# Optimization experiments

Measured on AMD Instinct MI355X. Metric: run time of the kernel, lower is better.

Reference implementation:

```python
"""Hybrid bidirectional encoder layer (parallel head groups, Hymba-style).

Per layer (sandwich RMSNorm around every sub-layer, Conformer macaron FFNs):
  x = x + 0.5 * post1(SwiGLU_1(pre1(x)))
  h = pre_mix(x); z = h @ w_in           (one combined input projection)
     z -> [pool channels | q | k | v]
     mixer A: multi-scale centred pooling (windows 2,4,8,16), minus token,
              per-group linear map, per-channel scale      -> (B,S,POOL_DIM)
     mixer B: dilated sliding-window attention, 3 head groups with
              (window, dilation) = (128,1),(512,4),(2048,16), ALiBi bias,
              group outputs weighted by their softmax denominators
                                                            -> (B,S,ATTN_DIM)
  x = x + post_mix(concat(A, B) @ w_out)
  x = x + 0.5 * post2(SwiGLU_2(pre2(x)))
Input x: (BATCH, SEQ, D_MODEL) float32; output: (BATCH, SEQ, D_MODEL).
All per-layer weights carry a leading DEPTH axis.
"""
import math
import jax, jax.numpy as jnp
from jax import lax
import numpy as np

D_MODEL = 1024
BATCH = 8
SEQ = 8192
DEPTH = 1

HEAD_DIM = 64
POOL_WINDOWS = (2, 4, 8, 16)
POOL_GROUP_DIM = D_MODEL // 16
POOL_DIM = len(POOL_WINDOWS) * POOL_GROUP_DIM
ATTN_GROUPS = ((128, 1), (512, 4), (2048, 16))
N_ATTN_HEADS = (D_MODEL - POOL_DIM) // HEAD_DIM
HEADS_PER_GROUP = N_ATTN_HEADS // len(ATTN_GROUPS)
ATTN_DIM = N_ATTN_HEADS * HEAD_DIM
D_MIX = POOL_DIM + ATTN_DIM
D_IN = POOL_DIM + 3 * ATTN_DIM
D_FF = 64 * int(math.ceil(8 * D_MODEL / (3 * 64)))
RMS_EPS = 1e-6


def alibi_slopes():
    s = np.array([2.0 ** (-8.0 * (i + 1) / N_ATTN_HEADS) for i in range(N_ATTN_HEADS)], np.float32)
    return jnp.asarray(s)


def rmsnorm(x, g):
    xf = x.astype(jnp.float32)
    y = xf * lax.rsqrt(jnp.mean(xf * xf, axis=-1, keepdims=True) + RMS_EPS)
    return (y * g.astype(jnp.float32)).astype(x.dtype)


def swiglu(h, w_gate, w_up, w_down):
    return (jax.nn.silu(h @ w_gate) * (h @ w_up)) @ w_down


def pool_mixer(u, w_lin, scale):
    """u: (B,S,POOL_DIM). Centred mean over [t - w/2, t + w/2) (boundary-clipped,
    divided by actual count) minus the token, per-group linear, per-channel scale."""
    B, S, _ = u.shape
    G = len(POOL_WINDOWS)
    uf = u.astype(jnp.float32).reshape(B, S, G, POOL_GROUP_DIM)
    csum = jnp.concatenate([jnp.zeros((B, 1, G, POOL_GROUP_DIM), jnp.float32),
                            jnp.cumsum(uf, axis=1)], axis=1)
    t = jnp.arange(S)
    outs = []
    for g, w in enumerate(POOL_WINDOWS):
        lo = jnp.clip(t - w // 2, 0, S)
        hi = jnp.clip(t - w // 2 + w, 0, S)
        cg = csum[:, :, g]
        win_sum = jnp.take(cg, hi, axis=1) - jnp.take(cg, lo, axis=1)
        mean = win_sum / (hi - lo).astype(jnp.float32)[None, :, None]
        outs.append(mean - uf[:, :, g])
    y = jnp.stack(outs, axis=2).astype(u.dtype)
    y = jnp.einsum('bsgc,gce->bsge', y, w_lin)
    return y.reshape(B, S, POOL_DIM) * scale


def dilated_window_attention(q, k, v, window, dilation, slopes):
    """q,k,v: (B,S,H,Dh). Each query t attends to t + j*dilation for
    |j| <= (window/2)/dilation (both sides, plus itself), keys gathered by stride
    via the residue-class reshape; banded blocks of size n_side. ALiBi bias
    -m_h * |t - s|. Returns normalised output (B,S,H,Dh) and log-denominator (B,S,H)."""
    B, S, H, Dh = q.shape
    n_side = (window // 2) // dilation
    blk = n_side
    L = S // dilation
    nb = -(-L // blk)
    Lp = nb * blk

    def to_sub(a):
        return a.reshape(B, L, dilation, H, Dh).transpose(0, 2, 1, 3, 4).reshape(B * dilation, L, H, Dh)

    def windows(a):
        a = jnp.pad(to_sub(a), ((0, 0), (blk, Lp - L + blk), (0, 0), (0, 0)))
        a = a.reshape(-1, nb + 2, blk, H, Dh)
        return jnp.concatenate([a[:, :-2], a[:, 1:-1], a[:, 2:]], axis=2)

    qs = jnp.pad(to_sub(q), ((0, 0), (0, Lp - L), (0, 0), (0, 0))).reshape(-1, nb, blk, H, Dh)
    kw, vw = windows(k), windows(v)

    rel = jnp.arange(3 * blk)[None, :] - blk - jnp.arange(blk)[:, None]
    key_idx = (jnp.arange(nb)[:, None] - 1) * blk + jnp.arange(3 * blk)[None, :]
    valid = (jnp.abs(rel) <= n_side)[None] & ((key_idx >= 0) & (key_idx < L))[:, None, :]
    dist = (jnp.abs(rel) * dilation).astype(jnp.float32)
    bias = -slopes.astype(jnp.float32)[:, None, None] * dist[None]

    s = jnp.einsum('znqhd,znkhd->znhqk', qs, kw).astype(jnp.float32) * (Dh ** -0.5)
    s = jnp.where(valid[None, :, None], s + bias[None, None], -jnp.inf)
    m = jnp.max(s, axis=-1, keepdims=True)
    p = jnp.exp(s - m)
    den = jnp.sum(p, axis=-1)
    o = jnp.einsum('znhqk,znkhd->znqhd', p, vw.astype(jnp.float32))
    den_t = jnp.swapaxes(den, 2, 3)
    o = o / den_t[..., None]
    lse = jnp.swapaxes(m[..., 0], 2, 3) + jnp.log(den_t)

    def from_sub(a):
        a = a.reshape((B, dilation, Lp) + a.shape[3:])[:, :, :L]
        a = jnp.swapaxes(a, 1, 2)
        return a.reshape((B, S) + a.shape[3:])

    return from_sub(o), from_sub(lse)


def attention_mixer(q, k, v):
    """q,k,v: (B,S,N_ATTN_HEADS,HEAD_DIM) -> (B,S,ATTN_DIM)."""
    B, S = q.shape[:2]
    slopes = alibi_slopes()
    outs, lses = [], []
    for gi, (window, dilation) in enumerate(ATTN_GROUPS):
        hs = slice(gi * HEADS_PER_GROUP, (gi + 1) * HEADS_PER_GROUP)
        o, lse = dilated_window_attention(q[:, :, hs], k[:, :, hs], v[:, :, hs],
                                          window, dilation, slopes[hs])
        outs.append(o)
        lses.append(lse)
    alpha = jax.nn.softmax(jnp.stack(lses, axis=0), axis=0)
    o = jnp.concatenate([outs[g] * alpha[g][..., None] for g in range(len(ATTN_GROUPS))], axis=2)
    return o.reshape(B, S, ATTN_DIM).astype(q.dtype)


def setup_inputs(seed: int = 0) -> dict:
    key = jax.random.key(seed)
    ks = jax.random.split(key, 20)
    f32 = jnp.float32

    def nrm(k, shape, fan_in):
        return jax.random.normal(k, shape, f32) * (fan_in ** -0.5)

    def gain(k, n):
        return 1.0 + 0.02 * jax.random.normal(k, (DEPTH, n), f32)

    return {
        "x": jax.random.normal(ks[0], (BATCH, SEQ, D_MODEL), f32),
        "g_ffn1_pre": gain(ks[1], D_MODEL),
        "w1_gate": nrm(ks[2], (DEPTH, D_MODEL, D_FF), D_MODEL),
        "w1_up": nrm(ks[3], (DEPTH, D_MODEL, D_FF), D_MODEL),
        "w1_down": nrm(ks[4], (DEPTH, D_FF, D_MODEL), D_FF),
        "g_ffn1_post": gain(ks[5], D_MODEL),
        "g_mix_pre": gain(ks[6], D_MODEL),
        "w_in": nrm(ks[7], (DEPTH, D_MODEL, D_IN), D_MODEL),
        "w_pool_lin": nrm(ks[8], (DEPTH, len(POOL_WINDOWS), POOL_GROUP_DIM, POOL_GROUP_DIM), POOL_GROUP_DIM),
        "pool_scale": gain(ks[9], POOL_DIM),
        "w_out": nrm(ks[10], (DEPTH, D_MIX, D_MODEL), D_MIX),
        "g_mix_post": gain(ks[11], D_MODEL),
        "g_ffn2_pre": gain(ks[12], D_MODEL),
        "w2_gate": nrm(ks[13], (DEPTH, D_MODEL, D_FF), D_MODEL),
        "w2_up": nrm(ks[14], (DEPTH, D_MODEL, D_FF), D_MODEL),
        "w2_down": nrm(ks[15], (DEPTH, D_FF, D_MODEL), D_FF),
        "g_ffn2_post": gain(ks[16], D_MODEL),
    }


def reference(x, g_ffn1_pre, w1_gate, w1_up, w1_down, g_ffn1_post, g_mix_pre, w_in,
              w_pool_lin, pool_scale, w_out, g_mix_post, g_ffn2_pre, w2_gate, w2_up,
              w2_down, g_ffn2_post):
    B, S, _ = x.shape
    for l in range(DEPTH):
        x = x + 0.5 * rmsnorm(swiglu(rmsnorm(x, g_ffn1_pre[l]), w1_gate[l], w1_up[l], w1_down[l]),
                              g_ffn1_post[l])
        h = rmsnorm(x, g_mix_pre[l])
        z = h @ w_in[l]
        u = z[..., :POOL_DIM]
        qkv = z[..., POOL_DIM:].reshape(B, S, 3, N_ATTN_HEADS, HEAD_DIM)
        a_pool = pool_mixer(u, w_pool_lin[l], pool_scale[l])
        a_attn = attention_mixer(qkv[:, :, 0], qkv[:, :, 1], qkv[:, :, 2])
        mix = jnp.concatenate([a_pool.astype(x.dtype), a_attn.astype(x.dtype)], axis=-1) @ w_out[l]
        x = x + rmsnorm(mix, g_mix_post[l])
        x = x + 0.5 * rmsnorm(swiglu(rmsnorm(x, g_ffn2_pre[l]), w2_gate[l], w2_up[l], w2_down[l]),
                              g_ffn2_post[l])
    return x
```

## Files before the change

kernel.hip:

```cpp
#include <hip/hip_runtime.h>
#include <hip/hip_cooperative_groups.h>
#include <cstdio>
#include <cstdint>
namespace cg = cooperative_groups;

#define LAS __attribute__((address_space(3)))
typedef unsigned short bf16_t;
typedef short bf16x8 __attribute__((ext_vector_type(8)));
typedef short s16x4 __attribute__((ext_vector_type(4)));
typedef float f32x4 __attribute__((ext_vector_type(4)));
typedef float f32x2 __attribute__((ext_vector_type(2)));
typedef unsigned u32x4 __attribute__((ext_vector_type(4)));
typedef unsigned u32x2 __attribute__((ext_vector_type(2)));
typedef __bf16 bf16v2 __attribute__((ext_vector_type(2)));

constexpr int BATCH = 8, SEQ = 8192, DM = 1024, MROWS = BATCH * SEQ;
constexpr int DFF = 2752, DFFP = 2816;
constexpr int NGU = 2 * DFFP;
constexpr int DIN = 2560, NHEAD = 12;
constexpr int QOFF = 256, KOFF_Z = 1024, VOFF_Z = 1792;
constexpr float RMS_EPS = 1e-6f;

constexpr size_t MiB = 1u << 20;
constexpr size_t WS_WGU1 = 0, WS_WD1 = 12 * MiB, WS_WIN = 18 * MiB, WS_WOUT = 24 * MiB, WS_WGU2 = 26 * MiB, WS_WD2 = 38 * MiB, WS_WLT = 44 * MiB;
constexpr size_t WS_CTL = 48 * MiB, CTL_BYTES = 16384;
constexpr size_t WS_LSE = 45 * MiB;
constexpr size_t WS_H = 64 * MiB;
constexpr size_t WS_Y = 192 * MiB;
constexpr size_t WS_A = 320 * MiB;
constexpr size_t WS_XB = 672 * MiB;
constexpr size_t WS_END = 800 * MiB;
static_assert((size_t)NGU * DM * 2 <= 12 * MiB && (size_t)DM * DFFP * 2 <= 6 * MiB && (size_t)DIN * DM * 2 <= 6 * MiB, "weight map");

__device__ __forceinline__ unsigned pk_bf16(float lo, float hi) { f32x2 v = {lo, hi}; bf16v2 c = __builtin_convertvector(v, bf16v2); return __builtin_bit_cast(unsigned, c); }
__device__ __forceinline__ float bf_lo(unsigned u) { return __uint_as_float(u << 16); }
__device__ __forceinline__ float bf_hi(unsigned u) { return __uint_as_float(u & 0xffff0000u); }
__device__ __forceinline__ float wave_sum(float v) {
#pragma unroll
    for (int o = 1; o < 64; o <<= 1) v += __shfl_xor(v, o);
    return v;
}

namespace pg8 {
constexpr int BM = 256, BK = 64, HALF = 128, HTB = HALF * BK * 2, STAGE_BYTES = 8 * HTB, NXCD = 8, WGM = 8;
__host__ __device__ __forceinline__ int lds_byte(int r, int c) { const int st = (r >> 4) * 2 + (c >> 5), rr = r & 15, cc = c & 31, ob = rr * 64 + cc * 2; return st * 1024 + (ob ^ (((ob >> 9) & 1) << 5)); }
__host__ __device__ __forceinline__ void stage_rc(int b, int& R, int& C) { const int st = b / 1024, sb = b % 1024, swz = sb ^ (((sb >> 9) & 1) << 5); R = (st >> 1) * 16 + swz / 64; C = (st & 1) * 32 + (swz % 64) / 2; }
__host__ __device__ __forceinline__ int perm32(int rho) { const int n = rho >> 4, i = rho & 15; return 8 * (i >> 2) + 4 * n + (i & 3); }

struct Unit { int pm, pn; };
struct Gemm { const bf16_t* A; const bf16_t* Bt; int M, N, K; };

struct StaticOrder {
    int nM, nN, nwg, G, c;
    __host__ __device__ void init(int M, int N, int G_, int c_) { nM = M / BM; nN = N / BM; nwg = nM * nN; G = G_; c = c_; }
    __host__ __device__ bool next(int i, Unit& u) const {
        const long L = (long)i * G + c; if (L >= nwg) return false;
        int wgid = (int)L; { const int q = nwg / NXCD, r = nwg % NXCD, xcd = wgid % NXCD, off = wgid / NXCD; wgid = (xcd < r ? xcd * (q + 1) : r * (q + 1) + (xcd - r) * q) + off; }
        const int nig = WGM * nN, gid = wgid / nig, fm = gid * WGM, gsz = (nM - fm) < WGM ? (nM - fm) : WGM;
        u.pm = fm + ((wgid % nig) % gsz); u.pn = (wgid % nig) / gsz; return true;
    }
    __device__ __forceinline__ void a_ready(const Unit&) const {}
    __device__ __forceinline__ void done(const Unit&) const {}
};

constexpr int EPI_PITCH = 144, EPI_WAVE_BYTES = 16 * EPI_PITCH;
struct EpiBf16 {
    static constexpr bool PERM = true, AFTER_DRAIN = false;
    bf16_t* O; int ldc;
    __device__ __forceinline__ void operator()(const f32x4 (&acc)[2][2][4][2], const Unit& u, int wr, int wc, int fr, int fq, LAS unsigned char* stg) const {
        const int lane = fr + 16 * fq, r4 = lane >> 2, c4 = lane & 3;
        bf16_t* base = O + (size_t)(u.pm * BM + wr * 64 + r4) * ldc + u.pn * BM + wc * 32 + c4 * 8;
        LAS unsigned char* wp = stg + fr * EPI_PITCH + fq * 16; const LAS unsigned char* rp = stg + r4 * EPI_PITCH + c4 * 16;
#pragma unroll
        for (int ai = 0; ai < 2; ++ai)
#pragma unroll
            for (int m = 0; m < 4; ++m) {
#pragma unroll
                for (int bj = 0; bj < 2; ++bj) { const f32x4 v0 = acc[ai][bj][m][0], v1 = acc[ai][bj][m][1];
                    u32x4 w; w.x = pk_bf16(v0[0], v0[1]); w.y = pk_bf16(v0[2], v0[3]); w.z = pk_bf16(v1[0], v1[1]); w.w = pk_bf16(v1[2], v1[3]);
                    *(LAS u32x4*)(wp + bj * 64) = w; }
                bf16_t* rowp = base + (size_t)(ai * HALF + m * 16) * ldc;
#pragma unroll
                for (int bj = 0; bj < 2; ++bj) { const u32x4 v = *(const LAS u32x4*)(rp + bj * 64); *(u32x4*)(rowp + bj * HALF) = v; }
            }
    }
};
__device__ __forceinline__ unsigned silu_mul_pk(float g0, float g1, float u0, float u1) {
    const f32x2 g = {g0, g1}, u = {u0, u1}; const f32x2 t = g * -1.44269504089f;
    f32x2 e; e.x = __builtin_amdgcn_exp2f(t.x); e.y = __builtin_amdgcn_exp2f(t.y);
    const f32x2 d = e + 1.0f; f32x2 r; r.x = __builtin_amdgcn_rcpf(d.x); r.y = __builtin_amdgcn_rcpf(d.y);
    const f32x2 o = (g * u) * r; return pk_bf16(o.x, o.y); }
struct EpiSwiGLU {
    static constexpr bool PERM = true, AFTER_DRAIN = false;
    bf16_t* O; int ldc;
    __device__ __forceinline__ void operator()(const f32x4 (&acc)[2][2][4][2], const Unit& u, int wr, int wc, int fr, int fq, LAS unsigned char* stg) const {
        const int lane = fr + 16 * fq, r4 = lane >> 2, c4 = lane & 3;
        bf16_t* base = O + (size_t)(u.pm * BM + wr * 64 + r4) * ldc + u.pn * HALF + wc * 32 + c4 * 8;
// ... 154 lines not shown
};

__device__ __forceinline__ XcdBarrier xcd_barrier_post(unsigned* bar, volatile LAS unsigned* st) {
    XcdBarrier b; b.bar = bar; b.x = xb_xcc_id(); b.st = st;
    if (threadIdx.x == 0) (void)xb_add(&bar[XB_XCNT(b.x)], 1u);
    return b;
}
__device__ __forceinline__ void xcd_barrier_complete(unsigned* bar, unsigned x, unsigned& nloc, unsigned& nx) {
    const unsigned G = gridDim.x * gridDim.y * gridDim.z;
    unsigned sum, cnt, mine, sp = 0u;
    for (;;) {
        sum = 0u; cnt = 0u; mine = 0u;
#pragma unroll
        for (unsigned j = 0; j < 16; ++j) { const unsigned c = xb_ld(&bar[XB_XCNT(j)]); sum += c; cnt += (c > 0u) ? 1u : 0u; mine = (j == x) ? c : mine; }
        if (sum == G) break;
        __builtin_amdgcn_s_sleep(1);
        if ((++sp & 255u) == 0u) { if (xb_ld(&bar[XB_TMO])) break; if (sp > XB_SPIN_CAP) { atomicAdd(&bar[XB_TMO], 1u); break; } }
    }
    nloc = mine > 0u ? mine : 1u; nx = cnt > 0u ? cnt : 1u;
}

__device__ __forceinline__ void xcd_barrier(const XcdBarrier& b) {
    asm volatile("s_waitcnt vmcnt(0)" ::: "memory");
    __syncthreads();
    if (threadIdx.x == 0) {
        unsigned* bar = b.bar;
        __builtin_amdgcn_s_waitcnt(0);
        unsigned nloc = b.st[0], nx = b.st[1];
        if (nloc == 0u) { xcd_barrier_complete(bar, b.x, nloc, nx); b.st[0] = nloc; b.st[1] = nx; }
        const unsigned old = xb_add(&bar[XB_XSUB(b.x)], 1u);
        const unsigned gen = old / nloc;
        if (old + 1u == (gen + 1u) * nloc) {
            __builtin_amdgcn_fence(__ATOMIC_RELEASE, "agent");
            asm volatile("s_waitcnt vmcnt(0)" ::: "memory");
            const unsigned og = xb_add(&bar[XB_TOP], 1u);
            const unsigned tg = og / nx;
            if (og + 1u == (tg + 1u) * nx) xb_add(&bar[XB_TOPGEN], 1u);
            else XB_SPIN(xb_ld(&bar[XB_TOPGEN]) == tg, bar);
            __builtin_amdgcn_fence(__ATOMIC_ACQUIRE, "agent");
            xb_add(&bar[XB_XGEN(b.x)], 1u);
            asm volatile("s_waitcnt vmcnt(0)" ::: "memory");
        } else {
            XB_SPIN(xb_ld(&bar[XB_XGEN(b.x)]) == gen, bar);
            __builtin_amdgcn_fence(__ATOMIC_ACQUIRE, "agent");
            asm volatile("s_waitcnt vmcnt(0)" ::: "memory");
        }
    }
    __syncthreads();
}

constexpr int NWAVES = 8, NTHREADS = NWAVES * 64;
constexpr int RING_BYTES = 131072, BARST_OFF = RING_BYTES + 8 * pg8::EPI_WAVE_BYTES, LDS_BYTES = BARST_OFF + 64;

__device__ __forceinline__ void transpose_item(const float* W, int N, bf16_t* WT, int ldt, int k0, int n0, int drow0, LAS float* scr, int lane) {
    float wv[32];
#pragma unroll
    for (int i = 0; i < 32; ++i) { const int kk = 2 * i + (lane >> 5); wv[i] = W[(size_t)(k0 + kk) * N + n0 + (lane & 31)]; }
#pragma unroll
    for (int i = 0; i < 32; ++i) { const int kk = 2 * i + (lane >> 5); scr[kk * 33 + (lane & 31)] = wv[i]; }
    asm volatile("s_waitcnt lgkmcnt(0)" ::: "memory");
    const int c = lane & 7;
#pragma unroll
    for (int j = 0; j < 4; ++j) { const int n = (lane >> 3) + 8 * j; const LAS float* s = scr + (8 * c) * 33 + n;
        u32x4 o; o.x = pk_bf16(s[0 * 33], s[1 * 33]); o.y = pk_bf16(s[2 * 33], s[3 * 33]); o.z = pk_bf16(s[4 * 33], s[5 * 33]); o.w = pk_bf16(s[6 * 33], s[7 * 33]);
        *(u32x4*)(WT + (size_t)(drow0 + n) * ldt + k0 + 8 * c) = o; }
    asm volatile("s_waitcnt lgkmcnt(0)" ::: "memory");
}

struct Args { const float* in[17]; float* out; unsigned char* ws; int ph_lo, ph_hi; };

__device__ __forceinline__ void p0_weights(const Args& a, LAS unsigned char* lds, int gw, int NGW, int wave, int lane, int gtid, int NGT) {
    LAS float* scr = (LAS float*)(lds + wave * 16384);
    unsigned char* ws = a.ws;
    constexpr int I_G = (DM / 64) * (DFF / 32);
    constexpr int I_D = (DFF / 64) * (DM / 32);
    constexpr int I_IN = (DM / 64) * (DIN / 32);
    constexpr int I_OUT = (DM / 64) * (DM / 32);
    constexpr int NITEMS = 2 * (2 * I_G + I_D) + I_IN + I_OUT;
    for (int it = gw; it < NITEMS; it += NGW) {
        int r = it;
        bool done = false;
#pragma unroll
        for (int f = 0; f < 2; ++f) {
            if (done) break;
            const float* Wg = a.in[f ? 13 : 2]; const float* Wu = a.in[f ? 14 : 3]; const float* Wd = a.in[f ? 15 : 4];
            bf16_t* WGU = (bf16_t*)(ws + (f ? WS_WGU2 : WS_WGU1)); bf16_t* WD = (bf16_t*)(ws + (f ? WS_WD2 : WS_WD1));
            if (r < 2 * I_G) { const int up = r >= I_G; const int q = up ? r - I_G : r; const int nblk = DFF / 32, kb = q / nblk, nb = q % nblk, n0 = nb * 32;
                transpose_item(up ? Wu : Wg, DFF, WGU, DM, kb * 64, n0, 256 * (n0 >> 7) + (n0 & 127) + (up ? 128 : 0), scr, lane); done = true; break; }
            r -= 2 * I_G;
            if (r < I_D) { const int nblk = DM / 32, kb = r / nblk, nb = r % nblk; transpose_item(Wd, DM, WD, DFFP, kb * 64, nb * 32, nb * 32, scr, lane); done = true; break; }
            r -= I_D;
        }
        if (done) continue;
        if (r < I_IN) { const int nblk = DIN / 32, kb = r / nblk, nb = r % nblk; transpose_item(a.in[7], DIN, (bf16_t*)(ws + WS_WIN), DM, kb * 64, nb * 32, nb * 32, scr, lane); continue; }
        r -= I_IN;
        { const int nblk = DM / 32, kb = r / nblk, nb = r % nblk; transpose_item(a.in[10], DM, (bf16_t*)(ws + WS_WOUT), DM, kb * 64, nb * 32, nb * 32, scr, lane); }
    }
    for (int f = 0; f < 2; ++f) {
        u32x4* WGU = (u32x4*)(ws + (f ? WS_WGU2 : WS_WGU1)); u32x4* WD = (u32x4*)(ws + (f ? WS_WD2 : WS_WD1));
        for (int i = gtid; i < 128 * 128; i += NGT) { const int pr = i >> 7, c = i & 127; const int row = 256 * 21 + (pr < 64 ? 64 + pr : 128 + pr); WGU[(size_t)row * (DM / 8) + c] = (u32x4){0u, 0u, 0u, 0u}; }
        for (int i = gtid; i < 1024 * 8; i += NGT) { const int row = i >> 3, c = i & 7; WD[(size_t)row * (DFFP / 8) + (DFF / 8) + c] = (u32x4){0u, 0u, 0u, 0u}; }
    }
    { bf16_t* wlt = (bf16_t*)(ws + WS_WLT); const float* wl = a.in[8];
      for (int i = gtid; i < 4 * 64 * 64; i += NGT) { const int g = i >> 12, e = (i >> 6) & 63, c = i & 63; wlt[i] = (bf16_t)(pk_bf16(wl[g * 4096 + c * 64 + e], 0.f) & 0xffffu); } }
}

template <bool XIN_BF, bool HAS_Y, int XOUT, bool WRITE_H>
__device__ __forceinline__ void norm_pass(const void* xin_, const bf16_t* y, const float* gpost, float coef, void* xout_, const float* gnext, bf16_t* hout, int gw, int NGW, int lane) {
    f32x4 gp[4], gn[4];
#pragma unroll
    for (int j = 0; j < 4; ++j) { gp[j] = HAS_Y ? *(const f32x4*)(gpost + 4 * lane + 256 * j) : (f32x4){0.f, 0.f, 0.f, 0.f}; gn[j] = WRITE_H ? *(const f32x4*)(gnext + 4 * lane + 256 * j) : (f32x4){0.f, 0.f, 0.f, 0.f}; }
    f32x4 nv[4]; u32x2 nxr[4]; u32x2 nyr[4];
#define NP_LOAD(r_) do { \
        if constexpr (XIN_BF) { const u32x2* xr = (const u32x2*)((const bf16_t*)xin_ + (size_t)(r_) * DM) + lane; _Pragma("unroll") for (int j = 0; j < 4; ++j) nxr[j] = xr[64 * j]; } \
        else { const f32x4* xr = (const f32x4*)((const float*)xin_ + (size_t)(r_) * DM) + lane; _Pragma("unroll") for (int j = 0; j < 4; ++j) nv[j] = xr[64 * j]; } \
        if constexpr (HAS_Y) { const u32x2* yr = (const u32x2*)(y + (size_t)(r_) * DM) + lane; _Pragma("unroll") for (int j = 0; j < 4; ++j) nyr[j] = yr[64 * j]; } } while (0)
    if (gw < MROWS) NP_LOAD(gw);
    for (int row = gw; row < MROWS; row += NGW) {
        f32x4 v[4]; u32x2 yraw[4];
#pragma unroll
        for (int j = 0; j < 4; ++j) {
            if constexpr (XIN_BF) v[j] = (f32x4){bf_lo(nxr[j].x), bf_hi(nxr[j].x), bf_lo(nxr[j].y), bf_hi(nxr[j].y)}; else v[j] = nv[j];
            if constexpr (HAS_Y) yraw[j] = nyr[j]; }
        const int nrow = row + NGW;
        if (nrow < MROWS) NP_LOAD(nrow);
        if constexpr (HAS_Y) {
            f32x4 yv[4]; float ss = 0.f;
#pragma unroll
            for (int j = 0; j < 4; ++j) { const u32x2 u = yraw[j]; yv[j] = (f32x4){bf_lo(u.x), bf_hi(u.x), bf_lo(u.y), bf_hi(u.y)}; ss += (yv[j].x * yv[j].x + yv[j].y * yv[j].y) + (yv[j].z * yv[j].z + yv[j].w * yv[j].w); }
            const float r = coef * __builtin_amdgcn_rsqf(wave_sum(ss) * (1.0f / DM) + RMS_EPS);
#pragma unroll
            for (int j = 0; j < 4; ++j) v[j] = v[j] + yv[j] * gp[j] * r;
        }
        if constexpr (XOUT == 1) {
            f32x4* xo = (f32x4*)((float*)xout_ + (size_t)row * DM) + lane;
#pragma unroll
            for (int j = 0; j < 4; ++j) xo[64 * j] = v[j];
        }
        if constexpr (XOUT == 2) {
            u32x2* xo = (u32x2*)((bf16_t*)xout_ + (size_t)row * DM) + lane;
#pragma unroll
            for (int j = 0; j < 4; ++j) xo[64 * j] = (u32x2){pk_bf16(v[j].x, v[j].y), pk_bf16(v[j].z, v[j].w)};
        }
        if constexpr (WRITE_H) {
            float ss = 0.f;
#pragma unroll
            for (int j = 0; j < 4; ++j) ss += (v[j].x * v[j].x + v[j].y * v[j].y) + (v[j].z * v[j].z + v[j].w * v[j].w);
            const float r = __builtin_amdgcn_rsqf(wave_sum(ss) * (1.0f / DM) + RMS_EPS);
            u32x2* ho = (u32x2*)(hout + (size_t)row * DM) + lane;
#pragma unroll
            for (int j = 0; j < 4; ++j) { const f32x4 h = v[j] * gn[j] * r; ho[64 * j] = (u32x2){pk_bf16(h.x, h.y), pk_bf16(h.z, h.w)}; }
        }
    }
#undef NP_LOAD
}

template <int GI>
__device__ __forceinline__ void pool_task(const bf16_t* z, const bf16_t* wlt, const float* pscale, bf16_t* mix, int strip, int lane) {
    constexpr int HW = 1 << GI, WN = 2 * HW;
    const int fr = lane & 15, fq = lane >> 4;
    const int row = strip * 16 + fr, t = row & (SEQ - 1), bbase = row - t;
    const int lo = max(t - HW, 0), hi = min(t + HW, SEQ);
    const float inv = 1.0f / (float)(hi - lo);
    bf16x8 yb[2];
#pragma unroll
    for (int kk = 0; kk < 2; ++kk) {
        const int c0 = GI * 64 + 8 * fq + 32 * kk;
        u32x4 ld[WN];
#pragma unroll
        for (int i = 0; i < WN; ++i) { const int tt = min(max(t - HW + i, 0), SEQ - 1); ld[i] = *(const u32x4*)(z + (size_t)(bbase + tt) * DIN + c0); }
        float s[8];
#pragma unroll
        for (int e = 0; e < 8; ++e) s[e] = 0.f;
#pragma unroll
        for (int i = 0; i < WN; ++i) { const int tt = t - HW + i; const float mk = (tt >= 0 && tt < SEQ) ? 1.0f : 0.0f; const u32x4 u = ld[i];
            s[0] += mk * bf_lo(u.x); s[1] += mk * bf_hi(u.x); s[2] += mk * bf_lo(u.y); s[3] += mk * bf_hi(u.y); s[4] += mk * bf_lo(u.z); s[5] += mk * bf_hi(u.z); s[6] += mk * bf_lo(u.w); s[7] += mk * bf_hi(u.w); }
        const u32x4 u = ld[HW];
        u32x4 p; p.x = pk_bf16(s[0] * inv - bf_lo(u.x), s[1] * inv - bf_hi(u.x)); p.y = pk_bf16(s[2] * inv - bf_lo(u.y), s[3] * inv - bf_hi(u.y));
        p.z = pk_bf16(s[4] * inv - bf_lo(u.z), s[5] * inv - bf_hi(u.z)); p.w = pk_bf16(s[6] * inv - bf_lo(u.w), s[7] * inv - bf_hi(u.w));
        yb[kk] = __builtin_bit_cast(bf16x8, p);
    }
#pragma unroll
    for (int eb = 0; eb < 4; ++eb) {
        f32x4 acc = {0.f, 0.f, 0.f, 0.f};
#pragma unroll
        for (int kk = 0; kk < 2; ++kk) { const bf16x8 wa = *(const bf16x8*)(wlt + (size_t)GI * 4096 + (16 * eb + fr) * 64 + 8 * fq + 32 * kk);
            acc = __builtin_amdgcn_mfma_f32_16x16x32_bf16(wa, yb[kk], acc, 0, 0, 0); }
        const f32x4 sc = *(const f32x4*)(pscale + GI * 64 + 16 * eb + 4 * fq);
        acc = acc * sc;
        *(u32x2*)(mix + (size_t)row * DM + GI * 64 + 16 * eb + 4 * fq) = (u32x2){pk_bf16(acc.x, acc.y), pk_bf16(acc.z, acc.w)};
    }
}
__device__ __forceinline__ void pool_phase(const bf16_t* z, const bf16_t* wlt, const float* pscale, bf16_t* mix, int gw, int NGW, int lane) {
    for (int strip = gw; strip < MROWS / 16; strip += NGW) {
        pool_task<0>(z, wlt, pscale, mix, strip, lane); pool_task<1>(z, wlt, pscale, mix, strip, lane);
        pool_task<2>(z, wlt, pscale, mix, strip, lane); pool_task<3>(z, wlt, pscale, mix, strip, lane);
    }
}

constexpr int AT_PITCH = 144, AT_ROWS = 272, AT_KOFF = 0, AT_VOFF = AT_ROWS * AT_PITCH;
struct AtUnit { int h, dsh, L, n0; size_t rowbase; };
__device__ __forceinline__ AtUnit at_decode(int unit) {
    AtUnit u; const int bh = unit >> 6, j = unit & 63, b = bh / NHEAD; u.h = bh - b * NHEAD; const int g = u.h >> 2;
    u.dsh = 2 * g; u.L = SEQ >> u.dsh;
    const int r = j >> (6 - u.dsh), c = j & ((64 >> u.dsh) - 1); u.n0 = c * 128; u.rowbase = (size_t)b * SEQ + r; return u;
}
__device__ __forceinline__ void at_fetch(const bf16_t* z, const AtUnit& u, int tid, int w, int fr, int fq, u32x4 (&kv)[4], u32x4 (&vv)[4], bf16x8 (&qf)[2]) {
#pragma unroll
    for (int i = 0; i < 4; ++i) { const int id = tid + NTHREADS * i, row = id >> 3, ch = id & 7, n = u.n0 - 64 + row;
        kv[i] = (u32x4){0u, 0u, 0u, 0u}; vv[i] = kv[i];
        if (n >= 0 && n < u.L) { const bf16_t* src = z + (u.rowbase + ((size_t)n << u.dsh)) * DIN + u.h * 64 + ch * 8; kv[i] = *(const u32x4*)(src + KOFF_Z); vv[i] = *(const u32x4*)(src + VOFF_Z); } }
    const size_t qrow = u.rowbase + ((size_t)(u.n0 + 16 * w + fr) << u.dsh);
#pragma unroll
    for (int kk = 0; kk < 2; ++kk) qf[kk] = *(const bf16x8*)(z + qrow * DIN + QOFF + u.h * 64 + 8 * fq + 32 * kk);
}
__device__ __forceinline__ void attn_phase(LAS unsigned char* lds, const bf16_t* z, bf16_t* mix, float* lse, int G, int bid, int tid) {
    const int lane = tid & 63, w = __builtin_amdgcn_readfirstlane(tid >> 6), fr = lane & 15, fq = lane >> 4;
    constexpr int NUNITS = BATCH * NHEAD * 64;
    for (int i = tid; i < 16 * AT_PITCH / 4; i += NTHREADS) { ((LAS unsigned*)(lds + AT_VOFF + 256 * AT_PITCH))[i] = 0u; ((LAS unsigned*)(lds + AT_KOFF + 256 * AT_PITCH))[i] = 0u; }
    u32x4 kv[4], vv[4]; bf16x8 qn[2];
    if (bid < NUNITS) { const AtUnit u0 = at_decode(bid); at_fetch(z, u0, tid, w, fr, fq, kv, vv, qn); }
    for (int unit = bid; unit < NUNITS; unit += G) {
        const AtUnit u = at_decode(unit);
        const int h = u.h, dsh = u.dsh, L = u.L, n0 = u.n0;
        __syncthreads();
#pragma unroll
        for (int i = 0; i < 4; ++i) { const int id = tid + NTHREADS * i, row = id >> 3, ch = id & 7;
            *(LAS u32x4*)(lds + AT_KOFF + row * AT_PITCH + ch * 16) = kv[i]; *(LAS u32x4*)(lds + AT_VOFF + row * AT_PITCH + ch * 16) = vv[i]; }
        bf16x8 qf[2]; qf[0] = qn[0]; qf[1] = qn[1];
        const size_t qrow = u.rowbase + ((size_t)(n0 + 16 * w + fr) << dsh);
        __syncthreads();
        if (unit + G < NUNITS) { const AtUnit un = at_decode(unit + G); at_fetch(z, un, tid, w, fr, fq, kv, vv, qn); }
        f32x4 s[9];
#pragma unroll
        for (int kt = 0; kt < 9; ++kt) {
            const LAS unsigned char* kp = lds + AT_KOFF + (16 * w + 16 * kt + fr) * AT_PITCH + 16 * fq;
            const bf16x8 a0 = *(const LAS bf16x8*)kp, a1 = *(const LAS bf16x8*)(kp + 64);
            f32x4 acc = {0.f, 0.f, 0.f, 0.f};
            acc = __builtin_amdgcn_mfma_f32_16x16x32_bf16(a0, qf[0], acc, 0, 0, 0);
            acc = __builtin_amdgcn_mfma_f32_16x16x32_bf16(a1, qf[1], acc, 0, 0, 0);
            s[kt] = acc;
        }
        const float c1 = 0.125f * 1.44269504089f;
        const float c2 = exp2f(-8.0f * (float)(h + 1) / 12.0f) * (float)(1 << dsh) * 1.44269504089f;
        float mx = -INFINITY;
#pragma unroll
        for (int kt = 0; kt < 9; ++kt)
#pragma unroll
            for (int e = 0; e < 4; ++e) {
                const int rel = 16 * kt + 4 * fq + e - 64 - fr;
                const int nk = n0 + 16 * w + fr + rel;
                const bool ok = (rel >= -64) && (rel <= 64) && (nk >= 0) && (nk < L);
                const float v = ok ? s[kt][e] * c1 - c2 * (float)(rel < 0 ? -rel : rel) : -INFINITY;
                s[kt][e] = v; mx = fmaxf(mx, v);
            }
        mx = fmaxf(mx, __shfl_xor(mx, 16)); mx = fmaxf(mx, __shfl_xor(mx, 32));
        float sum = 0.f;
#pragma unroll
        for (int kt = 0; kt < 9; ++kt)
#pragma unroll
            for (int e = 0; e < 4; ++e) { const float p = __builtin_amdgcn_exp2f(s[kt][e] - mx); s[kt][e] = p; sum += p; }
        sum += __shfl_xor(sum, 16); sum += __shfl_xor(sum, 32);
        f32x4 o[4];
#pragma unroll
        for (int db = 0; db < 4; ++db) o[db] = (f32x4){0.f, 0.f, 0.f, 0.f};
        const int tq = (lane & 15) >> 2, tp = lane & 3;
#pragma unroll
        for (int cc = 0; cc < 5; ++cc) {
            u32x4 pp; pp.x = pk_bf16(s[2 * cc][0], s[2 * cc][1]); pp.y = pk_bf16(s[2 * cc][2], s[2 * cc][3]);
            if (cc < 4) { pp.z = pk_bf16(s[2 * cc + 1][0], s[2 * cc + 1][1]); pp.w = pk_bf16(s[2 * cc + 1][2], s[2 * cc + 1][3]); } else { pp.z = 0u; pp.w = 0u; }
            const bf16x8 pb = __builtin_bit_cast(bf16x8, pp);
            const LAS unsigned char* vp = lds + AT_VOFF + (16 * w + 32 * cc + 4 * fq + tq) * AT_PITCH + 8 * tp;
#pragma unroll
            for (int db = 0; db < 4; ++db) {
                const s16x4 v0 = __builtin_amdgcn_ds_read_tr16_b64_v4i16((LAS s16x4*)(vp + 32 * db));
                const s16x4 v1 = __builtin_amdgcn_ds_read_tr16_b64_v4i16((LAS s16x4*)(vp + 16 * AT_PITCH + 32 * db));
                const bf16x8 va = {v0[0], v0[1], v0[2], v0[3], v1[0], v1[1], v1[2], v1[3]};
                o[db] = __builtin_amdgcn_mfma_f32_16x16x32_bf16(va, pb, o[db], 0, 0, 0);
            }
        }
        const float inv = 1.0f / sum;
        bf16_t* op = mix + qrow * DM + 256 + h * 64 + 4 * fq;
#pragma unroll
        for (int db = 0; db < 4; ++db) { const f32x4 v = o[db] * inv; *(u32x2*)(op + 16 * db) = (u32x2){pk_bf16(v.x, v.y), pk_bf16(v.z, v.w)}; }
        if (fq == 0) lse[qrow * NHEAD + h] = (mx + __builtin_amdgcn_logf(sum)) * 0.69314718056f;
    }
    __syncthreads();
}

__device__ __forceinline__ void alpha_pass(bf16_t* mix, const float* lse, int gw, int NGW, int lane) {
    const int hg = lane >> 4;
    for (int row = gw; row < MROWS; row += NGW) {
        const float* lr = lse + (size_t)row * NHEAD;
        const float l0 = lr[hg], l1 = lr[4 + hg], l2 = lr[8 + hg];
        const float m = fmaxf(l0, fmaxf(l1, l2));
        const float e0 = __expf(l0 - m), e1 = __expf(l1 - m), e2 = __expf(l2 - m);
        const float inv = 1.0f / (e0 + e1 + e2);
        const float al[3] = {e0 * inv, e1 * inv, e2 * inv};
        u32x2* p = (u32x2*)(mix + (size_t)row * DM + 256) + lane;
#pragma unroll
        for (int i = 0; i < 3; ++i) { const u32x2 u = p[64 * i]; const float a = al[i];
            p[64 * i] = (u32x2){pk_bf16(bf_lo(u.x) * a, bf_hi(u.x) * a), pk_bf16(bf_lo(u.y) * a, bf_hi(u.y) * a)}; }
    }
}

__global__ void __launch_bounds__(NTHREADS, 2) fwd_kernel(Args args) {
    extern __shared__ __attribute__((aligned(16))) unsigned char lds_raw[];
    LAS unsigned char* lds = (LAS unsigned char*)lds_raw;
    cg::grid_group grid = cg::this_grid();
    const int tid = threadIdx.x, lane = tid & 63, wave = __builtin_amdgcn_readfirstlane(tid >> 6);
    const int G = gridDim.x, bid = blockIdx.x;
    const int gw = bid * NWAVES + wave, NGW = G * NWAVES, gtid = bid * NTHREADS + tid, NGT = G * NTHREADS;
    unsigned char* ws = args.ws;
    bf16_t* WGU1 = (bf16_t*)(ws + WS_WGU1); bf16_t* WD1 = (bf16_t*)(ws + WS_WD1); bf16_t* WIN = (bf16_t*)(ws + WS_WIN); bf16_t* WOUT = (bf16_t*)(ws + WS_WOUT);
    bf16_t* WGU2 = (bf16_t*)(ws + WS_WGU2); bf16_t* WD2 = (bf16_t*)(ws + WS_WD2); bf16_t* WLT = (bf16_t*)(ws + WS_WLT);
    float* LSE = (float*)(ws + WS_LSE);
    bf16_t* HB = (bf16_t*)(ws + WS_H); bf16_t* YB = (bf16_t*)(ws + WS_Y); bf16_t* AB = (bf16_t*)(ws + WS_A); bf16_t* ZB = AB; bf16_t* XB = (bf16_t*)(ws + WS_XB);
    const float* x = args.in[0]; float* out = args.out;
    const int lo = args.ph_lo, hi = args.ph_hi;
    if (tid < 16) ((LAS unsigned*)(lds + BARST_OFF))[tid] = 0u;
    __syncthreads();
    XcdBarrier bar = xcd_barrier_post((unsigned*)(ws + WS_CTL), (volatile LAS unsigned*)(lds + BARST_OFF));
    if (lo < 0) grid.sync();
#define IN(k) (lo <= (k) && (k) < hi)
#define SEAM(k) do { if (IN(k) && IN((k) + 1)) xcd_barrier(bar); } while (0)

    if (IN(0)) { p0_weights(args, lds, gw, NGW, wave, lane, gtid, NGT);
        norm_pass<false, false, 0, true>(x, nullptr, nullptr, 0.f, nullptr, args.in[1], HB, gw, NGW, lane); }
    SEAM(0);
    if (IN(1)) { pg8::Gemm g{HB, WGU1, MROWS, NGU, DM}; pg8::StaticOrder S; S.init(MROWS, NGU, G, bid); pg8::EpiSwiGLU E{AB, DFFP};
        pg8::gemm_phase<pg8::EpiSwiGLU, pg8::StaticOrder, true, true>(lds, g, S, E); }
    SEAM(1);
    if (IN(2)) { pg8::Gemm g{AB, WD1, MROWS, DM, DFFP}; pg8::StaticOrder S; S.init(MROWS, DM, G, bid); pg8::EpiBf16 E{YB, DM};
        pg8::gemm_phase<pg8::EpiBf16, pg8::StaticOrder, true, true>(lds, g, S, E); }
    SEAM(2);
    if (IN(3)) norm_pass<false, true, 2, true>(x, YB, args.in[5], 0.5f, XB, args.in[6], HB, gw, NGW, lane);
    SEAM(3);
    if (IN(4)) { pg8::Gemm g{HB, WIN, MROWS, DIN, DM}; pg8::StaticOrder S; S.init(MROWS, DIN, G, bid); pg8::EpiBf16 E{ZB, DIN};
        pg8::gemm_phase<pg8::EpiBf16, pg8::StaticOrder, true, true>(lds, g, S, E); }
    SEAM(4);
    if (IN(5)) { pool_phase(ZB, WLT, args.in[9], HB, gw, NGW, lane); attn_phase(lds, ZB, HB, LSE, G, bid, tid); }
    SEAM(5);
    if (IN(6)) alpha_pass(HB, LSE, gw, NGW, lane);
    SEAM(6);
    if (IN(7)) { pg8::Gemm g{HB, WOUT, MROWS, DM, DM}; pg8::StaticOrder S; S.init(MROWS, DM, G, bid); pg8::EpiBf16 E{YB, DM};
        pg8::gemm_phase<pg8::EpiBf16, pg8::StaticOrder, true, true>(lds, g, S, E); }
    SEAM(7);
    if (IN(8)) norm_pass<true, true, 2, true>(XB, YB, args.in[11], 1.0f, XB, args.in[12], HB, gw, NGW, lane);
    SEAM(8);
    if (IN(9)) { pg8::Gemm g{HB, WGU2, MROWS, NGU, DM}; pg8::StaticOrder S; S.init(MROWS, NGU, G, bid); pg8::EpiSwiGLU E{AB, DFFP};
        pg8::gemm_phase<pg8::EpiSwiGLU, pg8::StaticOrder, true, true>(lds, g, S, E); }
    SEAM(9);
    if (IN(10)) { pg8::Gemm g{AB, WD2, MROWS, DM, DFFP}; pg8::StaticOrder S; S.init(MROWS, DM, G, bid); pg8::EpiBf16 E{YB, DM};
        pg8::gemm_phase<pg8::EpiBf16, pg8::StaticOrder, true, true>(lds, g, S, E); }
    SEAM(10);
    if (IN(11)) norm_pass<true, true, 1, false>(XB, YB, args.in[16], 0.5f, out, nullptr, nullptr, gw, NGW, lane);
#undef IN
#undef SEAM
}

constexpr int NPHASES = 12;
#ifndef MK_PER_PHASE
#define MK_PER_PHASE 0
#endif

extern "C" void kernel_launch(void* const* d_in, const int* in_sizes, int n_in, void* d_out, int out_size, void* d_ws, size_t ws_size, hipStream_t stream) {
    static int grid = 0;
    if (grid == 0) {
        if (n_in != 17 || out_size != MROWS * DM || ws_size < WS_END) { fprintf(stderr, "kernel_launch: unexpected shapes (n_in %d out %d ws %zu)\n", n_in, out_size, ws_size); grid = -1; return; }
        int dev = 0, cus = 0, per_cu = 0;
        hipGetDevice(&dev);
        hipDeviceGetAttribute(&cus, hipDeviceAttributeMultiprocessorCount, dev);
        if (hipFuncSetAttribute((const void*)fwd_kernel, hipFuncAttributeMaxDynamicSharedMemorySize, LDS_BYTES) != hipSuccess) { fprintf(stderr, "kernel_launch: hipFuncSetAttribute failed\n"); grid = -1; return; }
        if (hipOccupancyMaxActiveBlocksPerMultiprocessor(&per_cu, (const void*)fwd_kernel, NTHREADS, LDS_BYTES) != hipSuccess || per_cu < 1) { fprintf(stderr, "kernel_launch: occupancy query gave %d\n", per_cu); per_cu = 1; }
        (void)hipGetLastError();
        grid = cus * per_cu;
        fprintf(stderr, "kernel_launch: cus %d per_cu %d grid %d\n", cus, per_cu, grid);
    }
    if (grid < 0) return;
    Args a{};
    for (int i = 0; i < 17; ++i) a.in[i] = (const float*)d_in[i];
    a.out = (float*)d_out; a.ws = (unsigned char*)d_ws;
#if MK_PER_PHASE
    for (int p = 0; p < NPHASES; ++p) { a.ph_lo = p; a.ph_hi = p + 1; hipLaunchKernelGGL(fwd_kernel, dim3(grid), dim3(NTHREADS), LDS_BYTES, stream, a); }
#else
    a.ph_lo = 0; a.ph_hi = NPHASES;
    if (hipMemsetAsync((char*)d_ws + WS_CTL, 0, CTL_BYTES, stream) != hipSuccess) { fprintf(stderr, "kernel_launch: memset failed\n"); return; }
    void* kargs[] = {&a};
    hipError_t e = hipLaunchCooperativeKernel((const void*)fwd_kernel, dim3(grid), dim3(NTHREADS), kargs, LDS_BYTES, stream);
    if (e != hipSuccess) fprintf(stderr, "kernel_launch: cooperative launch failed: %s (grid %d)\n", hipGetErrorString(e), grid);
#endif
}
```

Before: 2.842 ms.

## Fold RMSNorm gains and Q scale into weights; store residual as normalized bf16 plus row scale

RMSNorm pre-gains and the attention softmax scale are now folded into the transposed bf16 weights, so the GEMM inputs no longer need per-element gain multiplies. The residual stream is no longer kept in a separate bf16 buffer. It is represented as the normalized bf16 activation plus a per-row RMS factor, which removes one full bf16 read and write per norm pass. The attention inner loop uses a precomputed ALiBi distance table and only applies boundary masking on edge tiles. The GEMM group width WGM also drops from 8 to 4. The risk is extra bf16 rounding in the residual reconstruction, and the mixer outputs now go to XB.

```diff
diff --git a/kernel.hip b/kernel.hip
--- a/kernel.hip
+++ b/kernel.hip
@@ -20,10 +20,12 @@
 constexpr int DIN = 2560, NHEAD = 12;
 constexpr int QOFF = 256, KOFF_Z = 1024, VOFF_Z = 1792;
 constexpr float RMS_EPS = 1e-6f;
+constexpr float QSCALE = 0.125f * 1.44269504089f;
 
 constexpr size_t MiB = 1u << 20;
 constexpr size_t WS_WGU1 = 0, WS_WD1 = 12 * MiB, WS_WIN = 18 * MiB, WS_WOUT = 24 * MiB, WS_WGU2 = 26 * MiB, WS_WD2 = 38 * MiB, WS_WLT = 44 * MiB;
 constexpr size_t WS_CTL = 48 * MiB, CTL_BYTES = 16384;
+constexpr size_t WS_RINV = 50 * MiB;
 constexpr size_t WS_LSE = 45 * MiB;
 constexpr size_t WS_H = 64 * MiB;
 constexpr size_t WS_Y = 192 * MiB;
@@ -42,7 +44,7 @@
 }
 
 namespace pg8 {
-constexpr int BM = 256, BK = 64, HALF = 128, HTB = HALF * BK * 2, STAGE_BYTES = 8 * HTB, NXCD = 8, WGM = 8;
+constexpr int BM = 256, BK = 64, HALF = 128, HTB = HALF * BK * 2, STAGE_BYTES = 8 * HTB, NXCD = 8, WGM = 4;
 __host__ __device__ __forceinline__ int lds_byte(int r, int c) { const int st = (r >> 4) * 2 + (c >> 5), rr = r & 15, cc = c & 31, ob = rr * 64 + cc * 2; return st * 1024 + (ob ^ (((ob >> 9) & 1) << 5)); }
 __host__ __device__ __forceinline__ void stage_rc(int b, int& R, int& C) { const int st = b / 1024, sb = b % 1024, swz = sb ^ (((sb >> 9) & 1) << 5); R = (st >> 1) * 16 + swz / 64; C = (st & 1) * 32 + (swz % 64) / 2; }
 __host__ __device__ __forceinline__ int perm32(int rho) { const int n = rho >> 4, i = rho & 15; return 8 * (i >> 2) + 4 * n + (i & 3); }
@@ -303,17 +305,21 @@
 constexpr int NWAVES = 8, NTHREADS = NWAVES * 64;
 constexpr int RING_BYTES = 131072, BARST_OFF = RING_BYTES + 8 * pg8::EPI_WAVE_BYTES, LDS_BYTES = BARST_OFF + 64;
 
-__device__ __forceinline__ void transpose_item(const float* W, int N, bf16_t* WT, int ldt, int k0, int n0, int drow0, LAS float* scr, int lane) {
+__device__ __forceinline__ void transpose_item(const float* W, int N, bf16_t* WT, int ldt, int k0, int n0, int drow0, LAS float* scr, int lane, float scale = 1.0f, const float* gk = nullptr) {
     float wv[32];
 #pragma unroll
     for (int i = 0; i < 32; ++i) { const int kk = 2 * i + (lane >> 5); wv[i] = W[(size_t)(k0 + kk) * N + n0 + (lane & 31)]; }
+    if (gk) {
+#pragma unroll
+        for (int i = 0; i < 32; ++i) wv[i] *= gk[k0 + 2 * i + (lane >> 5)];
+    }
 #pragma unroll
     for (int i = 0; i < 32; ++i) { const int kk = 2 * i + (lane >> 5); scr[kk * 33 + (lane & 31)] = wv[i]; }
     asm volatile("s_waitcnt lgkmcnt(0)" ::: "memory");
     const int c = lane & 7;
 #pragma unroll
     for (int j = 0; j < 4; ++j) { const int n = (lane >> 3) + 8 * j; const LAS float* s = scr + (8 * c) * 33 + n;
-        u32x4 o; o.x = pk_bf16(s[0 * 33], s[1 * 33]); o.y = pk_bf16(s[2 * 33], s[3 * 33]); o.z = pk_bf16(s[4 * 33], s[5 * 33]); o.w = pk_bf16(s[6 * 33], s[7 * 33]);
+        u32x4 o; o.x = pk_bf16(s[0 * 33] * scale, s[1 * 33] * scale); o.y = pk_bf16(s[2 * 33] * scale, s[3 * 33] * scale); o.z = pk_bf16(s[4 * 33] * scale, s[5 * 33] * scale); o.w = pk_bf16(s[6 * 33] * scale, s[7 * 33] * scale);
         *(u32x4*)(WT + (size_t)(drow0 + n) * ldt + k0 + 8 * c) = o; }
     asm volatile("s_waitcnt lgkmcnt(0)" ::: "memory");
 }
@@ -337,13 +343,13 @@
             const float* Wg = a.in[f ? 13 : 2]; const float* Wu = a.in[f ? 14 : 3]; const float* Wd = a.in[f ? 15 : 4];
             bf16_t* WGU = (bf16_t*)(ws + (f ? WS_WGU2 : WS_WGU1)); bf16_t* WD = (bf16_t*)(ws + (f ? WS_WD2 : WS_WD1));
             if (r < 2 * I_G) { const int up = r >= I_G; const int q = up ? r - I_G : r; const int nblk = DFF / 32, kb = q / nblk, nb = q % nblk, n0 = nb * 32;
-                transpose_item(up ? Wu : Wg, DFF, WGU, DM, kb * 64, n0, 256 * (n0 >> 7) + (n0 & 127) + (up ? 128 : 0), scr, lane); done = true; break; }
+                transpose_item(up ? Wu : Wg, DFF, WGU, DM, kb * 64, n0, 256 * (n0 >> 7) + (n0 & 127) + (up ? 128 : 0), scr, lane, 1.0f, a.in[f ? 12 : 1]); done = true; break; }
             r -= 2 * I_G;
             if (r < I_D) { const int nblk = DM / 32, kb = r / nblk, nb = r % nblk; transpose_item(Wd, DM, WD, DFFP, kb * 64, nb * 32, nb * 32, scr, lane); done = true; break; }
             r -= I_D;
         }
         if (done) continue;
-        if (r < I_IN) { const int nblk = DIN / 32, kb = r / nblk, nb = r % nblk; transpose_item(a.in[7], DIN, (bf16_t*)(ws + WS_WIN), DM, kb * 64, nb * 32, nb * 32, scr, lane); continue; }
+        if (r < I_IN) { const int nblk = DIN / 32, kb = r / nblk, nb = r % nblk; transpose_item(a.in[7], DIN, (bf16_t*)(ws + WS_WIN), DM, kb * 64, nb * 32, nb * 32, scr, lane, (nb * 32 >= QOFF && nb * 32 < KOFF_Z) ? QSCALE : 1.0f, a.in[6]); continue; }
         r -= I_IN;
         { const int nblk = DM / 32, kb = r / nblk, nb = r % nblk; transpose_item(a.in[10], DM, (bf16_t*)(ws + WS_WOUT), DM, kb * 64, nb * 32, nb * 32, scr, lane); }
     }
@@ -356,22 +362,22 @@
       for (int i = gtid; i < 4 * 64 * 64; i += NGT) { const int g = i >> 12, e = (i >> 6) & 63, c = i & 63; wlt[i] = (bf16_t)(pk_bf16(wl[g * 4096 + c * 64 + e], 0.f) & 0xffffu); } }
 }
 
-template <bool XIN_BF, bool HAS_Y, int XOUT, bool WRITE_H>
-__device__ __forceinline__ void norm_pass(const void* xin_, const bf16_t* y, const float* gpost, float coef, void* xout_, const float* gnext, bf16_t* hout, int gw, int NGW, int lane) {
-    f32x4 gp[4], gn[4];
-#pragma unroll
-    for (int j = 0; j < 4; ++j) { gp[j] = HAS_Y ? *(const f32x4*)(gpost + 4 * lane + 256 * j) : (f32x4){0.f, 0.f, 0.f, 0.f}; gn[j] = WRITE_H ? *(const f32x4*)(gnext + 4 * lane + 256 * j) : (f32x4){0.f, 0.f, 0.f, 0.f}; }
-    f32x4 nv[4]; u32x2 nxr[4]; u32x2 nyr[4];
+template <bool XIN_N, bool HAS_Y, bool OUT_F32>
+__device__ __forceinline__ void norm_pass(const float* xin, bf16_t* hn, float* rinv, const bf16_t* y, const float* gpost, float coef, float* xout, int gw, int NGW, int lane) {
+    f32x4 gp[4];
+#pragma unroll
+    for (int j = 0; j < 4; ++j) gp[j] = HAS_Y ? *(const f32x4*)(gpost + 4 * lane + 256 * j) : (f32x4){0.f, 0.f, 0.f, 0.f};
+    f32x4 nv[4]; u32x2 nxr[4]; u32x2 nyr[4]; float nri = 0.f;
 #define NP_LOAD(r_) do { \
-        if constexpr (XIN_BF) { const u32x2* xr = (const u32x2*)((const bf16_t*)xin_ + (size_t)(r_) * DM) + lane; _Pragma("unroll") for (int j = 0; j < 4; ++j) nxr[j] = xr[64 * j]; } \
-        else { const f32x4* xr = (const f32x4*)((const float*)xin_ + (size_t)(r_) * DM) + lane; _Pragma("unroll") for (int j = 0; j < 4; ++j) nv[j] = xr[64 * j]; } \
+        if constexpr (XIN_N) { const u32x2* xr = (const u32x2*)(hn + (size_t)(r_) * DM) + lane; _Pragma("unroll") for (int j = 0; j < 4; ++j) nxr[j] = xr[64 * j]; nri = rinv[r_]; } \
+        else { const f32x4* xr = (const f32x4*)(xin + (size_t)(r_) * DM) + lane; _Pragma("unroll") for (int j = 0; j < 4; ++j) nv[j] = xr[64 * j]; } \
         if constexpr (HAS_Y) { const u32x2* yr = (const u32x2*)(y + (size_t)(r_) * DM) + lane; _Pragma("unroll") for (int j = 0; j < 4; ++j) nyr[j] = yr[64 * j]; } } while (0)
     if (gw < MROWS) NP_LOAD(gw);
     for (int row = gw; row < MROWS; row += NGW) {
         f32x4 v[4]; u32x2 yraw[4];
 #pragma unroll
         for (int j = 0; j < 4; ++j) {
-            if constexpr (XIN_BF) v[j] = (f32x4){bf_lo(nxr[j].x), bf_hi(nxr[j].x), bf_lo(nxr[j].y), bf_hi(nxr[j].y)}; else v[j] = nv[j];
+            if constexpr (XIN_N) v[j] = (f32x4){bf_lo(nxr[j].x), bf_hi(nxr[j].x), bf_lo(nxr[j].y), bf_hi(nxr[j].y)} * nri; else v[j] = nv[j];
             if constexpr (HAS_Y) yraw[j] = nyr[j]; }
         const int nrow = row + NGW;
         if (nrow < MROWS) NP_LOAD(nrow);
@@ -383,24 +389,20 @@
 #pragma unroll
             for (int j = 0; j < 4; ++j) v[j] = v[j] + yv[j] * gp[j] * r;
         }
-        if constexpr (XOUT == 1) {
-            f32x4* xo = (f32x4*)((float*)xout_ + (size_t)row * DM) + lane;
+        if constexpr (OUT_F32) {
+            f32x4* xo = (f32x4*)(xout + (size_t)row * DM) + lane;
 #pragma unroll
             for (int j = 0; j < 4; ++j) xo[64 * j] = v[j];
-        }
-        if constexpr (XOUT == 2) {
-            u32x2* xo = (u32x2*)((bf16_t*)xout_ + (size_t)row * DM) + lane;
-#pragma unroll
-            for (int j = 0; j < 4; ++j) xo[64 * j] = (u32x2){pk_bf16(v[j].x, v[j].y), pk_bf16(v[j].z, v[j].w)};
-        }
-        if constexpr (WRITE_H) {
+        } else {
             float ss = 0.f;
 #pragma unroll
             for (int j = 0; j < 4; ++j) ss += (v[j].x * v[j].x + v[j].y * v[j].y) + (v[j].z * v[j].z + v[j].w * v[j].w);
-            const float r = __builtin_amdgcn_rsqf(wave_sum(ss) * (1.0f / DM) + RMS_EPS);
-            u32x2* ho = (u32x2*)(hout + (size_t)row * DM) + lane;
-#pragma unroll
-            for (int j = 0; j < 4; ++j) { const f32x4 h = v[j] * gn[j] * r; ho[64 * j] = (u32x2){pk_bf16(h.x, h.y), pk_bf16(h.z, h.w)}; }
+            const float ms = wave_sum(ss) * (1.0f / DM) + RMS_EPS;
+            const float r = __builtin_amdgcn_rsqf(ms);
+            u32x2* ho = (u32x2*)(hn + (size_t)row * DM) + lane;
+#pragma unroll
+            for (int j = 0; j < 4; ++j) { const f32x4 h = v[j] * r; ho[64 * j] = (u32x2){pk_bf16(h.x, h.y), pk_bf16(h.z, h.w)}; }
+            if (lane == 0) rinv[row] = __builtin_sqrtf(ms);
         }
     }
 #undef NP_LOAD
@@ -469,6 +471,11 @@
     const int lane = tid & 63, w = __builtin_amdgcn_readfirstlane(tid >> 6), fr = lane & 15, fq = lane >> 4;
     constexpr int NUNITS = BATCH * NHEAD * 64;
     for (int i = tid; i < 16 * AT_PITCH / 4; i += NTHREADS) { ((LAS unsigned*)(lds + AT_VOFF + 256 * AT_PITCH))[i] = 0u; ((LAS unsigned*)(lds + AT_KOFF + 256 * AT_PITCH))[i] = 0u; }
+    float abst[9][4];
+#pragma unroll
+    for (int kt = 0; kt < 9; ++kt)
+#pragma unroll
+        for (int e = 0; e < 4; ++e) { const int rel = 16 * kt + 4 * fq + e - 64 - fr; abst[kt][e] = (rel < -64 || rel > 64) ? INFINITY : (float)(rel < 0 ? -rel : rel); }
     u32x4 kv[4], vv[4]; bf16x8 qn[2];
     if (bid < NUNITS) { const AtUnit u0 = at_decode(bid); at_fetch(z, u0, tid, w, fr, fq, kv, vv, qn); }
     for (int unit = bid; unit < NUNITS; unit += G) {
@@ -492,19 +499,23 @@
             acc = __builtin_amdgcn_mfma_f32_16x16x32_bf16(a1, qf[1], acc, 0, 0, 0);
             s[kt] = acc;
         }
-        const float c1 = 0.125f * 1.44269504089f;
-        const float c2 = exp2f(-8.0f * (float)(h + 1) / 12.0f) * (float)(1 << dsh) * 1.44269504089f;
-        float mx = -INFINITY;
+        const float negc2 = -exp2f(-8.0f * (float)(h + 1) / 12.0f) * (float)(1 << dsh) * 1.44269504089f;
 #pragma unroll
         for (int kt = 0; kt < 9; ++kt)
 #pragma unroll
-            for (int e = 0; e < 4; ++e) {
-                const int rel = 16 * kt + 4 * fq + e - 64 - fr;
-                const int nk = n0 + 16 * w + fr + rel;
-                const bool ok = (rel >= -64) && (rel <= 64) && (nk >= 0) && (nk < L);
-                const float v = ok ? s[kt][e] * c1 - c2 * (float)(rel < 0 ? -rel : rel) : -INFINITY;
-                s[kt][e] = v; mx = fmaxf(mx, v);
-            }
+            for (int e = 0; e < 4; ++e) s[kt][e] = __builtin_fmaf(abst[kt][e], negc2, s[kt][e]);
+        const int kb = n0 - 64 + 16 * w;
+        if (kb < 0 || kb + 144 > L) {
+#pragma unroll
+            for (int kt = 0; kt < 9; ++kt)
+#pragma unroll
+                for (int e = 0; e < 4; ++e) { const int nk = kb + 16 * kt + 4 * fq + e; s[kt][e] = ((unsigned)nk < (unsigned)L) ? s[kt][e] : -INFINITY; }
+        }
+        float mx = s[0][0];
+#pragma unroll
+        for (int kt = 0; kt < 9; ++kt)
+#pragma unroll
+            for (int e = 0; e < 4; ++e) mx = fmaxf(mx, s[kt][e]);
         mx = fmaxf(mx, __shfl_xor(mx, 16)); mx = fmaxf(mx, __shfl_xor(mx, 32));
         float sum = 0.f;
 #pragma unroll
@@ -565,7 +576,7 @@
     unsigned char* ws = args.ws;
     bf16_t* WGU1 = (bf16_t*)(ws + WS_WGU1); bf16_t* WD1 = (bf16_t*)(ws + WS_WD1); bf16_t* WIN = (bf16_t*)(ws + WS_WIN); bf16_t* WOUT = (bf16_t*)(ws + WS_WOUT);
     bf16_t* WGU2 = (bf16_t*)(ws + WS_WGU2); bf16_t* WD2 = (bf16_t*)(ws + WS_WD2); bf16_t* WLT = (bf16_t*)(ws + WS_WLT);
-    float* LSE = (float*)(ws + WS_LSE);
+    float* LSE = (float*)(ws + WS_LSE); float* RINV = (float*)(ws + WS_RINV);
     bf16_t* HB = (bf16_t*)(ws + WS_H); bf16_t* YB = (bf16_t*)(ws + WS_Y); bf16_t* AB = (bf16_t*)(ws + WS_A); bf16_t* ZB = AB; bf16_t* XB = (bf16_t*)(ws + WS_XB);
     const float* x = args.in[0]; float* out = args.out;
     const int lo = args.ph_lo, hi = args.ph_hi;
@@ -577,7 +588,7 @@
 #define SEAM(k) do { if (IN(k) && IN((k) + 1)) xcd_barrier(bar); } while (0)
 
     if (IN(0)) { p0_weights(args, lds, gw, NGW, wave, lane, gtid, NGT);
-        norm_pass<false, false, 0, true>(x, nullptr, nullptr, 0.f, nullptr, args.in[1], HB, gw, NGW, lane); }
+        norm_pass<false, false, false>(x, HB, RINV, nullptr, nullptr, 0.f, nullptr, gw, NGW, lane); }
     SEAM(0);
     if (IN(1)) { pg8::Gemm g{HB, WGU1, MROWS, NGU, DM}; pg8::StaticOrder S; S.init(MROWS, NGU, G, bid); pg8::EpiSwiGLU E{AB, DFFP};
         pg8::gemm_phase<pg8::EpiSwiGLU, pg8::StaticOrder, true, true>(lds, g, S, E); }
@@ -585,19 +596,19 @@
     if (IN(2)) { pg8::Gemm g{AB, WD1, MROWS, DM, DFFP}; pg8::StaticOrder S; S.init(MROWS, DM, G, bid); pg8::EpiBf16 E{YB, DM};
         pg8::gemm_phase<pg8::EpiBf16, pg8::StaticOrder, true, true>(lds, g, S, E); }
     SEAM(2);
-    if (IN(3)) norm_pass<false, true, 2, true>(x, YB, args.in[5], 0.5f, XB, args.in[6], HB, gw, NGW, lane);
+    if (IN(3)) norm_pass<true, true, false>(nullptr, HB, RINV, YB, args.in[5], 0.5f, nullptr, gw, NGW, lane);
     SEAM(3);
     if (IN(4)) { pg8::Gemm g{HB, WIN, MROWS, DIN, DM}; pg8::StaticOrder S; S.init(MROWS, DIN, G, bid); pg8::EpiBf16 E{ZB, DIN};
         pg8::gemm_phase<pg8::EpiBf16, pg8::StaticOrder, true, true>(lds, g, S, E); }
     SEAM(4);
-    if (IN(5)) { pool_phase(ZB, WLT, args.in[9], HB, gw, NGW, lane); attn_phase(lds, ZB, HB, LSE, G, bid, tid); }
+    if (IN(5)) { pool_phase(ZB, WLT, args.in[9], XB, gw, NGW, lane); attn_phase(lds, ZB, XB, LSE, G, bid, tid); }
     SEAM(5);
-    if (IN(6)) alpha_pass(HB, LSE, gw, NGW, lane);
+    if (IN(6)) alpha_pass(XB, LSE, gw, NGW, lane);
     SEAM(6);
-    if (IN(7)) { pg8::Gemm g{HB, WOUT, MROWS, DM, DM}; pg8::StaticOrder S; S.init(MROWS, DM, G, bid); pg8::EpiBf16 E{YB, DM};
+    if (IN(7)) { pg8::Gemm g{XB, WOUT, MROWS, DM, DM}; pg8::StaticOrder S; S.init(MROWS, DM, G, bid); pg8::EpiBf16 E{YB, DM};
         pg8::gemm_phase<pg8::EpiBf16, pg8::StaticOrder, true, true>(lds, g, S, E); }
     SEAM(7);
-    if (IN(8)) norm_pass<true, true, 2, true>(XB, YB, args.in[11], 1.0f, XB, args.in[12], HB, gw, NGW, lane);
+    if (IN(8)) norm_pass<true, true, false>(nullptr, HB, RINV, YB, args.in[11], 1.0f, nullptr, gw, NGW, lane);
     SEAM(8);
     if (IN(9)) { pg8::Gemm g{HB, WGU2, MROWS, NGU, DM}; pg8::StaticOrder S; S.init(MROWS, NGU, G, bid); pg8::EpiSwiGLU E{AB, DFFP};
         pg8::gemm_phase<pg8::EpiSwiGLU, pg8::StaticOrder, true, true>(lds, g, S, E); }
@@ -605,7 +616,7 @@
     if (IN(10)) { pg8::Gemm g{AB, WD2, MROWS, DM, DFFP}; pg8::StaticOrder S; S.init(MROWS, DM, G, bid); pg8::EpiBf16 E{YB, DM};
         pg8::gemm_phase<pg8::EpiBf16, pg8::StaticOrder, true, true>(lds, g, S, E); }
     SEAM(10);
-    if (IN(11)) norm_pass<true, true, 1, false>(XB, YB, args.in[16], 0.5f, out, nullptr, nullptr, gw, NGW, lane);
+    if (IN(11)) norm_pass<true, true, true>(nullptr, HB, RINV, YB, args.in[16], 0.5f, out, gw, NGW, lane);
 #undef IN
 #undef SEAM
 }
```

Result: faster. 2.738 ms (-3.6%).
